# Performance work log

Hardware: AMD Instinct MI355X
Metric: run time of the kernel (lower is better)

## Reference

```python
import math
import jax
import jax.numpy as jnp
from jax import lax

D_MODEL = 1024
BATCH = 4
SEQ = 8192
DEPTH = 4
DEC_BATCH = 16
DEC_SEQ = 64
PAST_LEN = 4096

CHUNK = 64
N_MIXERS = 4
Q_BLOCK = 128
NORM_EPS = 1e-6
ROPE_THETA = 10000.0
NEG_INF = -1e30
D_FF = 4 * D_MODEL

S5_GROUP = 16
S5_GROUPS = D_MODEL // S5_GROUP
S5_STATE = 64
S5_SCAN_BLOCK = 128
S5_DT_MIN = 1e-3
S5_DT_MAX = 1e-1

DIFF_HEADS = 8
DIFF_DH = D_MODEL // (2 * DIFF_HEADS)
DIFF_LAYER = 1
LAMBDA_INIT = 0.8 - 0.6 * math.exp(-0.3 * DIFF_LAYER)

MLA_HEADS = 16
MLA_Q_RANK = 256
MLA_KV_RANK = 128
MLA_NOPE = 64
MLA_ROPE = 32
MLA_V = 64
MLA_SCALE = (MLA_NOPE + MLA_ROPE) ** -0.5

SGU_CHUNK = 128
SGU_WIDTH = 2 * D_MODEL
SGU_GROUPS = 8
SGU_GDIM = SGU_WIDTH // SGU_GROUPS


def rmsnorm(x, g):
    xf = x.astype(jnp.float32)
    y = xf * lax.rsqrt(jnp.mean(xf * xf, axis=-1, keepdims=True) + NORM_EPS)
    return (y * g.astype(jnp.float32)).astype(x.dtype)


def modulate(x, g, shift, scale):
    return rmsnorm(x, g) * (1.0 + scale[:, None, :]) + shift[:, None, :]


def rope(x, pos):
    half = x.shape[-1] // 2
    inv_freq = ROPE_THETA ** (-jnp.arange(half, dtype=jnp.float32) / half)
    ang = pos.astype(jnp.float32)[:, None] * inv_freq[None, :]
    cos = jnp.cos(ang)[:, None, :]
    sin = jnp.sin(ang)[:, None, :]
    xf = x.astype(jnp.float32)
    x1, x2 = xf[..., :half], xf[..., half:]
    return jnp.concatenate([x1 * cos - x2 * sin, x1 * sin + x2 * cos], axis=-1).astype(x.dtype)


def block_causal_sweep(fn, q_parts, seq_len):
    nb = seq_len // Q_BLOCK
    key_chunk = jnp.arange(seq_len) // CHUNK

    def to_blocks(a):
        return jnp.moveaxis(a.reshape((a.shape[0], nb, Q_BLOCK) + a.shape[2:]), 1, 0)

    def body(args):
        j, qs = args
        q_chunk = (j * Q_BLOCK + jnp.arange(Q_BLOCK)) // CHUNK
        mask = key_chunk[None, :] <= q_chunk[:, None]
        return fn(qs, mask)

    out = lax.map(body, (jnp.arange(nb), tuple(to_blocks(a) for a in q_parts)))
    out = jnp.moveaxis(out, 0, 1)
    return out.reshape((out.shape[0], seq_len) + out.shape[3:])


def _lin_combine(e1, e2):
    a1, b1 = e1
    a2, b2 = e2
    return a1 * a2, a2 * b1 + b2


def s5_mixer(h, h0_re, h0_im, a_re, a_im, b_re, b_im, c_re, c_im, d, log_dt, w_glu_a, w_glu_b):
    B, L, _ = h.shape
    f32 = jnp.float32
    lam = lax.complex(a_re.astype(f32), a_im.astype(f32))
    dt = jnp.exp(log_dt.astype(f32))[:, None]
    a_bar = jnp.exp(lam * dt)
    b_bar = ((a_bar - 1.0) / lam)[..., None] * lax.complex(b_re.astype(f32), b_im.astype(f32))
    c_mat = lax.complex(c_re.astype(f32), c_im.astype(f32))
    u = h.astype(f32).reshape(B, L, S5_GROUPS, S5_GROUP)
    if h0_re is None:
        h0 = jnp.zeros((B, S5_GROUPS, S5_STATE), jnp.complex64)
    else:
        h0 = lax.complex(h0_re.astype(f32), h0_im.astype(f32))
    T = S5_SCAN_BLOCK if L % S5_SCAN_BLOCK == 0 else L
    ub = jnp.moveaxis(u.reshape(B, L // T, T, S5_GROUPS, S5_GROUP), 1, 0)

    def block(hc, u_blk):
        bu = jnp.einsum('gpc,btgc->btgp', b_bar, u_blk.astype(jnp.complex64))
        bu = bu.at[:, 0].add(a_bar * hc)
        a = jnp.broadcast_to(a_bar, bu.shape)
        _, hs = lax.associative_scan(_lin_combine, (a, bu), axis=1)
        y = jnp.real(jnp.einsum('gcp,btgp->btgc', c_mat, hs))
        return hs[:, -1], y

    h_last, ys = lax.scan(block, h0, ub)
    y = jnp.moveaxis(ys, 0, 1).reshape(B, L, D_MODEL) + d.astype(f32) * h.astype(f32)
    z = jax.nn.gelu(y).astype(h.dtype)
    out = (z @ w_glu_a) * jax.nn.sigmoid(z @ w_glu_b)
    return out, jnp.real(h_last).astype(h.dtype), jnp.imag(h_last).astype(h.dtype)


def diff_core(q, k, v, lam, mask):
    s = jnp.einsum('bqhcd,bkhcd->bhcqk', q, k, preferred_element_type=jnp.float32) * (DIFF_DH ** -0.5)
    if mask is not None:
        s = jnp.where(mask, s, NEG_INF)
    p = jax.nn.softmax(s, axis=-1)
    a = p[:, :, 0] - lam * p[:, :, 1]
    return jnp.einsum('bhqk,bkhe->bqhe', a, v).astype(v.dtype)


def diff_attn_mixer(h, pos, cache_k, cache_v, w_qkv, lq1, lk1, lq2, lk2, g_sub, w_o):
    B, L, _ = h.shape
    q, k, v = jnp.split(h @ w_qkv, 3, axis=-1)
    q = rope(q.reshape(B, L, 2 * DIFF_HEADS, DIFF_DH), pos).reshape(B, L, DIFF_HEADS, 2, DIFF_DH)
    k = rope(k.reshape(B, L, 2 * DIFF_HEADS, DIFF_DH), pos).reshape(B, L, DIFF_HEADS, 2, DIFF_DH)
    v = v.reshape(B, L, DIFF_HEADS, 2 * DIFF_DH)
    f32 = jnp.float32
    lam = (jnp.exp(jnp.sum(lq1.astype(f32) * lk1.astype(f32)))
           - jnp.exp(jnp.sum(lq2.astype(f32) * lk2.astype(f32))) + LAMBDA_INIT)
    if cache_k is None:
        o = block_causal_sweep(lambda qs, m: diff_core(qs[0], k, v, lam, m), (q,), L)
    else:
        P = cache_k.shape[1]
        k_all = jnp.concatenate([cache_k.reshape(B, P, DIFF_HEADS, 2, DIFF_DH), k], axis=1)
        v_all = jnp.concatenate([cache_v, v], axis=1)
        o = diff_core(q, k_all, v_all, lam, None)
    o = rmsnorm(o, g_sub) * (1.0 - LAMBDA_INIT)
    out = o.reshape(B, L, D_MODEL) @ w_o
    return out, k.reshape(B, L, DIFF_HEADS, 2 * DIFF_DH), v


def mla_core(q_nope, q_rope, k_nope, k_rope, v, mask):
    s = (jnp.einsum('bqhn,bkhn->bhqk', q_nope, k_nope, preferred_element_type=jnp.float32)
         + jnp.einsum('bqhe,bke->bhqk', q_rope, k_rope, preferred_element_type=jnp.float32)) * MLA_SCALE
    if mask is not None:
        s = jnp.where(mask, s, NEG_INF)
    p = jax.nn.softmax(s, axis=-1)
    return jnp.einsum('bhqk,bkhv->bqhv', p, v).astype(v.dtype)


def mla_mixer(h, pos, cache_ckv, cache_krope, w_dq, g_q, w_uq, w_dkv, g_kv, w_uk, w_uv, w_o):
    B, L, _ = h.shape
    q = (rmsnorm(h @ w_dq, g_q) @ w_uq).reshape(B, L, MLA_HEADS, MLA_NOPE + MLA_ROPE)
    q_nope = q[..., :MLA_NOPE]
    q_rope = rope(q[..., MLA_NOPE:], pos)
    kv = h @ w_dkv
    ckv = rmsnorm(kv[..., :MLA_KV_RANK], g_kv)
    krope = rope(kv[..., None, MLA_KV_RANK:], pos)[:, :, 0]
    if cache_ckv is None:
        ckv_all, krope_all = ckv, krope
    else:
        ckv_all = jnp.concatenate([cache_ckv, ckv], axis=1)
        krope_all = jnp.concatenate([cache_krope, krope], axis=1)
    k_nope = jnp.einsum('bkr,rhn->bkhn', ckv_all, w_uk)
    v = jnp.einsum('bkr,rhv->bkhv', ckv_all, w_uv)
    if cache_ckv is None:
        o = block_causal_sweep(lambda qs, m: mla_core(qs[0], qs[1], k_nope, krope_all, v, m),
                               (q_nope, q_rope), L)
    else:
        o = mla_core(q_nope, q_rope, k_nope, krope_all, v, None)
    out = o.reshape(B, L, MLA_HEADS * MLA_V) @ w_o
    return out, ckv, krope


def sgu_mixer(h, w_in, g_v, w_s, b_s, w_out):
    B, L, _ = h.shape
    u, v = jnp.split(jax.nn.gelu(h @ w_in), 2, axis=-1)
    v = rmsnorm(v, g_v)
    T = min(L, SGU_CHUNK)
    vb = v.reshape(B, L // T, T, SGU_GROUPS, SGU_GDIM)
    w = jnp.tril(w_s[:, :T, :T])
    sv = jnp.einsum('gts,bnsgd->bntgd', w, vb) + b_s[:, :T].T[:, :, None]
    out = (u * sv.reshape(B, L, SGU_WIDTH)) @ w_out
    return out, v


def sq_relu_mlp(h, w_up, w_down):
    return jnp.square(jax.nn.relu(h @ w_up)) @ w_down


def run_trunk(x, c, pos, past, p):
    new = {}
    cond = jax.nn.silu(c)
    for i in range(DEPTH):
        mod = cond @ p['w_ada'][i] + p['b_ada'][i]
        sh1, sc1, gt1, sh2, sc2, gt2 = jnp.split(mod, 6, axis=-1)
        h = modulate(x, p['g_mix'][i], sh1, sc1)
        kind = i % N_MIXERS
        if kind == 0:
            h0_re = None if past is None else past['s5_re']
            h0_im = None if past is None else past['s5_im']
            out, new['s5_re'], new['s5_im'] = s5_mixer(
                h, h0_re, h0_im, p['s5_a_re'], p['s5_a_im'], p['s5_b_re'], p['s5_b_im'],
                p['s5_c_re'], p['s5_c_im'], p['s5_d'], p['s5_log_dt'], p['s5_w_glu_a'], p['s5_w_glu_b'])
        elif kind == 1:
            ck = None if past is None else past['diff_k']
            cv = None if past is None else past['diff_v']
            out, new['diff_k'], new['diff_v'] = diff_attn_mixer(
                h, pos, ck, cv, p['diff_w_qkv'], p['diff_lambda_q1'], p['diff_lambda_k1'],
                p['diff_lambda_q2'], p['diff_lambda_k2'], p['diff_g_sub'], p['diff_w_o'])
        elif kind == 2:
            cc = None if past is None else past['mla_ckv']
            cr = None if past is None else past['mla_krope']
            out, new['mla_ckv'], new['mla_krope'] = mla_mixer(
                h, pos, cc, cr, p['mla_w_dq'], p['mla_g_q'], p['mla_w_uq'], p['mla_w_dkv'],
                p['mla_g_kv'], p['mla_w_uk'], p['mla_w_uv'], p['mla_w_o'])
        else:
            out, new['sgu_v'] = sgu_mixer(h, p['sgu_w_in'], p['sgu_g_v'], p['sgu_w_s'],
                                          p['sgu_b_s'], p['sgu_w_out'])
        x = x + (1.0 + gt1)[:, None, :] * out
        h = modulate(x, p['g_ffn'][i], sh2, sc2)
        x = x + (1.0 + gt2)[:, None, :] * sq_relu_mlp(h, p['w_up'][i], p['w_down'][i])
    return rmsnorm(x, p['g_final']), new


def setup_inputs(seed: int = 0) -> dict:
    key = jax.random.key(seed)
    keys = list(jax.random.split(key, 64))
    f32 = jnp.float32
    counter = [0]

    def nxt():
        k = keys[counter[0]]
        counter[0] += 1
        return k

    def nrm(shape, scale=1.0):
        return jax.random.normal(nxt(), shape, f32) * scale

# ... rest of the reference not shown
```

## Files before the change

kernel.hip:

```cpp
#include <hip/hip_runtime.h>
#include <hip/hip_cooperative_groups.h>
#include <stdint.h>
#include <stdio.h>
namespace cg = cooperative_groups;

#ifndef MK_SINGLE
#define MK_SINGLE 1
#endif

typedef unsigned short bf16_t;
typedef __attribute__((ext_vector_type(8))) short bf16x8;
typedef __attribute__((ext_vector_type(4))) short s16x4;
typedef __attribute__((ext_vector_type(4))) unsigned u32x4;
typedef __attribute__((ext_vector_type(16))) float f32x16;
typedef __bf16 bf2_t __attribute__((ext_vector_type(2)));
typedef float fl2_t __attribute__((ext_vector_type(2)));
#define DI __device__ __forceinline__
#define MFMA(a, b, c) __builtin_amdgcn_mfma_f32_32x32x16_bf16((a), (b), (c), 0, 0, 0)

constexpr int NTP = 32768, NTS = 1024, NT = 33792;
constexpr int SLK = 4160;
constexpr int KROWS = 99328;
constexpr float NORM_EPS = 1e-6f;
constexpr float LAMBDA_INIT = 0.35550906759096933f;
// ... 50 lines not shown
}
DI bf16_t f2bf(float a) { return (bf16_t)(pack2(a, 0.f) & 0xffffu); }
DI float bf2f(bf16_t v) { return __uint_as_float(((unsigned)v) << 16); }
DI float gelu_t(float x) {
  float u = 0.7978845608028654f * (x + 0.044715f * x * x * x);
  float t = 1.f - 2.f / (__expf(2.f * u) + 1.f);
  return 0.5f * x * (1.f + t);
}
DI float sigmoid_f(float x) { return 1.f / (1.f + __expf(-x)); }
DI int batch_of(int row) { return row < NTP ? (row >> 13) : 4 + ((row - NTP) >> 6); }
DI int pos_of(int row) { return row < NTP ? (row & 8191) : 4096 + ((row - NTP) & 63); }
DI int krow_of(int row) { return row < NTP ? row : NTP + ((row - NTP) >> 6) * SLK + 4096 + ((row - NTP) & 63); }
DI void rope_cs(int pos, float invf, float& c, float& s) {
  double t = (double)pos * (double)invf * 0.15915494309189535;
  t -= __builtin_rint(t);
  float ft = (float)t;
  c = __builtin_amdgcn_cosf(ft);
  s = __builtin_amdgcn_sinf(ft);
}
DI float wave_sum(float v) {
#pragma unroll
  for (int o = 32; o > 0; o >>= 1) v += __shfl_xor(v, o);
  return v;
}

DI unsigned xcc_id_() { return (unsigned)__builtin_amdgcn_s_getreg((3 << 11) | 20) & 0xFu; }
struct DynQ {
  unsigned* ctr; int G, per, nq, items, x0, pass, x;
};
DI DynQ dynq_init(const P& p, int qid, int items) {
  DynQ q; q.ctr = (unsigned*)(p.ws + W_CTRL) + 4096 + qid * 64; q.G = gridDim.x; q.nq = ((q.G & 7) == 0) ? 8 : 1; q.per = q.G / q.nq;
  q.items = items; q.x0 = (int)(xcc_id_() & 7u) % q.nq; q.pass = 0; q.x = q.x0; return q;
}
DI int dynq_pop(DynQ& q, int* s_slot) {
  for (;;) {
    if (q.pass >= q.nq) return -1;
    if (threadIdx.x == 0) *s_slot = (int)atomicAdd(&q.ctr[q.x * 8], 1u);
    __syncthreads();
    const int j = *s_slot;
    __syncthreads();
    const int it = (j / q.per) * q.G + q.x * q.per + (j % q.per);
    if (it < q.items) return it;
    ++q.pass; q.x = (q.x0 + q.pass) % q.nq;
  }
}


constexpr int LST = 72;
template <class AF, class BF, class EPI>
DI void gemm_tile(bf16_t* smem, AF af, BF bf, int nkt, EPI epi) {
  const int tid = threadIdx.x, lane = tid & 63, wave = tid >> 6;
  const int wm = wave >> 1, wn = wave & 1, r = lane & 31, h = lane >> 5;
  bf16_t* sA = smem;
  bf16_t* sB = smem + 2 * 128 * LST;
  f32x16 acc[2][2];
#pragma unroll
  for (int a = 0; a < 2; ++a)
#pragma unroll
    for (int b = 0; b < 2; ++b)
#pragma unroll
      for (int i = 0; i < 16; ++i) acc[a][b][i] = 0.f;
  const int lr = tid >> 3, lc = (tid & 7) * 8;
  u32x4 ra[4], rb[4];
#pragma unroll
  for (int i = 0; i < 4; ++i) {
    ra[i] = *(const u32x4*)(af(lr + 32 * i, 0) + lc);
    rb[i] = *(const u32x4*)(bf(lr + 32 * i, 0) + lc);
  }
#pragma unroll
  for (int i = 0; i < 4; ++i) {
    *(u32x4*)(sA + (lr + 32 * i) * LST + lc) = ra[i];
    *(u32x4*)(sB + (lr + 32 * i) * LST + lc) = rb[i];
  }
  __syncthreads();
  for (int kt = 0; kt < nkt; ++kt) {
    const bool more = (kt + 1 < nkt);
    if (more) {
#pragma unroll
      for (int i = 0; i < 4; ++i) {
        ra[i] = *(const u32x4*)(af(lr + 32 * i, kt + 1) + lc);
        rb[i] = *(const u32x4*)(bf(lr + 32 * i, kt + 1) + lc);
      }
    }
    __builtin_amdgcn_sched_barrier(0);
    const bf16_t* pa = sA + (kt & 1) * 128 * LST + (wm * 64 + r) * LST + h * 8;
    const bf16_t* pb = sB + (kt & 1) * 128 * LST + (wn * 64 + r) * LST + h * 8;
#pragma unroll
    for (int ks = 0; ks < 4; ++ks) {
      bf16x8 a0 = *(const bf16x8*)(pa + ks * 16);
      bf16x8 a1 = *(const bf16x8*)(pa + 32 * LST + ks * 16);
      bf16x8 b0 = *(const bf16x8*)(pb + ks * 16);
      bf16x8 b1 = *(const bf16x8*)(pb + 32 * LST + ks * 16);
      acc[0][0] = MFMA(a0, b0, acc[0][0]);
      acc[0][1] = MFMA(a0, b1, acc[0][1]);
      acc[1][0] = MFMA(a1, b0, acc[1][0]);
      acc[1][1] = MFMA(a1, b1, acc[1][1]);
    }
    if (more) {
      const int nb = ((kt + 1) & 1) * 128 * LST;
#pragma unroll
      for (int i = 0; i < 4; ++i) {
        *(u32x4*)(sA + nb + (lr + 32 * i) * LST + lc) = ra[i];
        *(u32x4*)(sB + nb + (lr + 32 * i) * LST + lc) = rb[i];
      }
    }
    __syncthreads();
  }
#pragma unroll
  for (int mi = 0; mi < 2; ++mi)
#pragma unroll
    for (int g = 0; g < 4; ++g) {
      float4 v0 = {acc[mi][0][4 * g], acc[mi][0][4 * g + 1], acc[mi][0][4 * g + 2], acc[mi][0][4 * g + 3]};
      float4 v1 = {acc[mi][1][4 * g], acc[mi][1][4 * g + 1], acc[mi][1][4 * g + 2], acc[mi][1][4 * g + 3]};
      epi(wm * 64 + mi * 32 + 8 * g + 4 * h, wn * 64 + r, v0, v1);
      __builtin_amdgcn_sched_barrier(0);
    }
}


DI int vperm_key(int key) { const int q = (key >> 2) & 3; const int q2 = ((q & 1) << 1) | (q >> 1); return (key & ~15) | (q2 << 2); }

DI void conv_k_slice(const P& p, long t0, int n) {
  const float* ck = p.in[6];
  bf16_t* Kb = (bf16_t*)(p.ws + W_BIG + B_KB);
  for (int i = 0; i < n; ++i) {
    const long idx = t0 + (long)i * 256 + threadIdx.x;
    if (idx < 16l * 4096 * 128) {
      const long rowc = idx >> 7; const int c8 = (int)(idx & 127) * 8;
      const int b = (int)(rowc >> 12), jk = (int)(rowc & 4095);
      const float4 a = *(const float4*)(ck + rowc * 1024 + c8), bq = *(const float4*)(ck + rowc * 1024 + c8 + 4);
      uint4 o = {pack2(a.x, a.y), pack2(a.z, a.w), pack2(bq.x, bq.y), pack2(bq.z, bq.w)};
      *(uint4*)(Kb + ((long)NTP + (long)b * SLK + jk) * 1024 + c8) = o;
    }
  }
}
DI void conv_v_slice(const P& p, long t0, int n) {
  const float* cv = p.in[7];
  bf16_t* VT = (bf16_t*)(p.ws + W_BIG + B_VTD);
  for (int i = 0; i < n; ++i) {
    const long idx = t0 + (long)i * 256 + threadIdx.x;
    if (idx < 16l * 512 * 1024) {
      const int hd = (int)(idx & 1023); const long t = idx >> 10;
      const int kg = (int)(t & 511), b = (int)(t >> 9);
      const float* src = cv + ((long)b * 4096 + kg * 8) * 1024 + hd;
      const float v0 = src[0], v1 = src[1024], v2 = src[2048], v3 = src[3072], v4 = src[4096], v5 = src[5120], v6 = src[6144], v7 = src[7168];
      bf16_t* vd = VT + 4l * 1024 * 8192 + (long)b * 1024 * SLK + (long)hd * SLK;
      *(uint2*)(vd + vperm_key(kg * 8)) = make_uint2(pack2(v0, v1), pack2(v2, v3));
      *(uint2*)(vd + vperm_key(kg * 8 + 4)) = make_uint2(pack2(v4, v5), pack2(v6, v7));
    }
  }
}


template <class EPI>
DI void gemm_tile256(bf16_t* smem, const bf16_t* __restrict__ Ab, int lda, const bf16_t* __restrict__ Bb, int ldb, int nkt, EPI epi) {
  const int tid = threadIdx.x, lane = tid & 63, wave = tid >> 6;
  const int wm = wave >> 1, wn = wave & 1, r = lane & 31, h = lane >> 5;
  bf16_t* sA = smem;
  bf16_t* sB = smem + 256 * LST;
  f32x16 acc[4][2];
#pragma unroll
  for (int a = 0; a < 4; ++a)
#pragma unroll
    for (int b = 0; b < 2; ++b)
#pragma unroll
      for (int i = 0; i < 16; ++i) acc[a][b][i] = 0.f;
  const int lr = tid >> 3, lc = (tid & 7) * 8;
  u32x4 rg[12];
  unsigned offa = (unsigned)(lr * lda + lc), offb = (unsigned)(lr * ldb + lc);
  const unsigned sta = 32u * lda, stb = 32u * ldb;
#pragma unroll
  for (int i = 0; i < 8; ++i) rg[i] = *(const u32x4*)(Ab + (offa + i * sta));
#pragma unroll
  for (int i = 0; i < 4; ++i) rg[8 + i] = *(const u32x4*)(Bb + (offb + i * stb));
  for (int kt = 0; kt < nkt; ++kt) {
    __syncthreads();
#pragma unroll
    for (int i = 0; i < 8; ++i) *(u32x4*)(sA + (lr + 32 * i) * LST + lc) = rg[i];
#pragma unroll
    for (int i = 0; i < 4; ++i) *(u32x4*)(sB + (lr + 32 * i) * LST + lc) = rg[8 + i];
    __syncthreads();
    if (kt + 1 < nkt) {
      offa += 64u; offb += 64u;
#pragma unroll
      for (int i = 0; i < 8; ++i) rg[i] = *(const u32x4*)(Ab + (offa + i * sta));
#pragma unroll
      for (int i = 0; i < 4; ++i) rg[8 + i] = *(const u32x4*)(Bb + (offb + i * stb));
    }
    __builtin_amdgcn_sched_barrier(0);
    const bf16_t* pa = sA + (wm * 128 + r) * LST + h * 8;
    const bf16_t* pb = sB + (wn * 64 + r) * LST + h * 8;
#pragma unroll
    for (int ks = 0; ks < 4; ++ks) {
      const bf16x8 b0 = *(const bf16x8*)(pb + ks * 16);
      const bf16x8 b1 = *(const bf16x8*)(pb + 32 * LST + ks * 16);
#pragma unroll
      for (int mi = 0; mi < 4; ++mi) {
        const bf16x8 a = *(const bf16x8*)(pa + mi * 32 * LST + ks * 16);
        acc[mi][0] = MFMA(a, b0, acc[mi][0]);
        acc[mi][1] = MFMA(a, b1, acc[mi][1]);
      }
    }
  }
  __syncthreads();
#pragma unroll
  for (int mi = 0; mi < 4; ++mi)
#pragma unroll
    for (int g = 0; g < 4; ++g) {
      float4 v0 = {acc[mi][0][4 * g], acc[mi][0][4 * g + 1], acc[mi][0][4 * g + 2], acc[mi][0][4 * g + 3]};
      float4 v1 = {acc[mi][1][4 * g], acc[mi][1][4 * g + 1], acc[mi][1][4 * g + 2], acc[mi][1][4 * g + 3]};
      epi(wm * 128 + mi * 32 + 8 * g + 4 * h, wn * 64 + r, v0, v1);
      __builtin_amdgcn_sched_barrier(0);
    }
}

template <bool SPLIT, class EPI>
DI void run_gemm256(const P& p, int qid, bf16_t* smem, const bf16_t* A, int lda, const bf16_t* B, int ldb, int mtiles, int ntiles, int nkt, EPI epi, int sidejob = 0) {
  const int T = mtiles * ntiles, G = gridDim.x;
  int full = T, S = 1;
  if (SPLIT) {
    const int R = T % G;
    if (R > 0) {
      full = T - R;
      S = 16;
      while (S > 1 && (S * R > G || S > nkt)) S >>= 1;
    }
  }
  const int items = full + (T - full) * S;
  __shared__ int s_git;
  DynQ dq = dynq_init(p, qid, items);
  for (;;) {
    const int it = dynq_pop(dq, &s_git);
    if (it < 0) break;
    int t = it, k0 = 0, nk = nkt; bool part = false;
    if (it >= full) { const int j = it - full; t = full + j / S; nk = nkt / S; k0 = (j % S) * nk; part = (S > 1); }
    const int mt = t / ntiles, nt = t % ntiles;
    const bf16_t* a0 = A + (long)mt * 256 * lda + k0 * 64;
    const bf16_t* b0 = B + (long)nt * 128 * ldb + k0 * 64;
    gemm_tile256(smem, a0, lda, b0, ldb, nk,
                 [=](int row0, int col, float4 v0, float4 v1) { epi(mt * 256 + row0, nt * 128 + col, v0, v1, part); });
    if (sidejob == 1) conv_k_slice(p, (long)it * 2048, 8);
    else if (sidejob == 2 && it < 1024) conv_v_slice(p, (long)it * 8192, 32);
  }
}

DI float f4get(const float4& v, int j) { return j == 0 ? v.x : (j == 1 ? v.y : (j == 2 ? v.z : v.w)); }

template <class F>
DI void prep_w(bf16_t* dst, int K, int N, int ld, F colsrc) {
  const long total = (long)N * (K / 8);
  for (long idx = (long)blockIdx.x * 256 + threadIdx.x; idx < total; idx += (long)gridDim.x * 256) {
    const int n = (int)(idx % N);
    const int kg = (int)(idx / N);
    const float* s = colsrc(n);
    uint4 o = {0u, 0u, 0u, 0u};
    if (s) {
      s += (long)kg * 8 * ld;
      float v0 = s[0], v1 = s[(long)ld], v2 = s[2l * ld], v3 = s[3l * ld], v4 = s[4l * ld], v5 = s[5l * ld], v6 = s[6l * ld], v7 = s[7l * ld];
      o.x = pack2(v0, v1); o.y = pack2(v2, v3); o.z = pack2(v4, v5); o.w = pack2(v6, v7);
    }
    *(uint4*)(dst + (long)n * K + kg * 8) = o;
  }
}

DI void phase0(const P& p, float* smf) {
  unsigned char* ws = p.ws;
  const int gt = blockIdx.x * 256 + threadIdx.x, gs = gridDim.x * 256;
  {
    float* modp = (float*)(ws + W_MODP);
    __shared__ int s_qmp;
    DynQ dq = dynq_init(p, 24, 768);
    for (;;) {
      const int it = dynq_pop(dq, &s_qmp);
      if (it < 0) break;
      const int kc = it / 96, ch = it % 96;
      __syncthreads();
      for (int e = threadIdx.x; e < 20 * 128; e += 256) {
        const int m = e >> 7, k = e & 127;
        const float c = (m < 4) ? p.in[2][m * 1024 + kc * 128 + k] : p.in[3][(m - 4) * 1024 + kc * 128 + k];
        smf[k * 20 + m] = c / (1.f + __expf(-c));
      }
      __syncthreads();
      const int n = ch * 256 + threadIdx.x;
      const int layer = n / 6144, col = n % 6144;
      const float* w = p.in[10] + ((long)(layer * 1024 + kc * 128)) * 6144 + col;
      float acc[20];
#pragma unroll
      for (int m = 0; m < 20; ++m) acc[m] = 0.f;
      for (int k = 0; k < 128; ++k) {
        const float wv = w[(long)k * 6144];
#pragma unroll
        for (int m = 0; m < 20; ++m) acc[m] += smf[k * 20 + m] * wv;
      }
#pragma unroll
      for (int m = 0; m < 20; ++m) modp[(long)(kc * 20 + m) * 24576 + n] = acc[m];
    }
  }
  {
    float2* ap = (float2*)(ws + W_AP);
    for (int idx = gt; idx < 64 * 65 * 64; idx += gs) {
      const int g = idx / (65 * 64), tau = (idx / 64) % 65, pp = idx & 63;
      const float dt = expf(p.in[24][g]);
      const float are = p.in[17][g * 64 + pp], aim = p.in[18][g * 64 + pp];
      const float mag = expf(are * dt * (float)tau);
      double t = (double)aim * (double)dt * (double)tau * 0.15915494309189535;
      t -= __builtin_rint(t);
      const float ft = (float)t;
      ap[idx] = make_float2(mag * __builtin_amdgcn_cosf(ft), mag * __builtin_amdgcn_sinf(ft));
    }
    float2* bb = (float2*)(ws + W_BBAR);
    for (int idx = gt; idx < 64 * 64 * 16; idx += gs) {
      const int g = idx / 1024, pp = (idx >> 4) & 63;
      const float dt = expf(p.in[24][g]);
      const float are = p.in[17][g * 64 + pp], aim = p.in[18][g * 64 + pp];
      const float mag = expf(are * dt);
      double t = (double)aim * (double)dt * 0.15915494309189535;
      t -= __builtin_rint(t);
      const float ft = (float)t;
      const float nr = mag * __builtin_amdgcn_cosf(ft) - 1.f, ni = mag * __builtin_amdgcn_sinf(ft);
      const float den = are * are + aim * aim;
      const float qr = (nr * are + ni * aim) / den, qi = (ni * are - nr * aim) / den;
      const float br = p.in[19][idx], bi = p.in[20][idx];
      bb[idx] = make_float2(qr * br - qi * bi, qr * bi + qi * br);
    }
  }
  if (gt == 0) {
    float s1 = 0.f, s2 = 0.f;
    for (int i = 0; i < 64; ++i) { s1 += p.in[28][i] * p.in[29][i]; s2 += p.in[30][i] * p.in[31][i]; }
    *(float*)(ws + W_LAM) = expf(s1) - expf(s2) + LAMBDA_INIT;
  }
  {
    bf16_t* w1 = (bf16_t*)(ws + W_WS1);
    bf16_t* w2 = (bf16_t*)(ws + W_WS2);
    const float* wsrc = p.in[44];
    for (int idx = gt; idx < 8 * 128 * 128; idx += gs) {
      const int g = idx >> 14, t = (idx >> 7) & 127, s = idx & 127;
      w1[idx] = f2bf(s <= t ? wsrc[idx] : 0.f);
      const int tt = t & 63, ss = s & 63;
      w2[idx] = f2bf(((t >> 6) == (s >> 6) && ss <= tt) ? wsrc[(g * 128 + tt) * 128 + ss] : 0.f);
    }
  }
#ifndef REP_W
#define REP_W 1
#endif
#pragma unroll 1
  for (int rep = 0; rep < REP_W; ++rep) {
  for (int l = 0; l < 4; ++l) {
    const float* up = p.in[14] + (long)l * 1024 * 4096;
    prep_w((bf16_t*)(ws + W_WUP) + (long)l * 4096 * 1024, 1024, 4096, 4096, [=](int n) { return up + n; });
    const float* dn = p.in[15] + (long)l * 4096 * 1024;
    prep_w((bf16_t*)(ws + W_WDN) + (long)l * 1024 * 4096, 4096, 1024, 1024, [=](int n) { return dn + n; });
  }
  {
    const float* ga = p.in[25]; const float* gb = p.in[26];
    prep_w((bf16_t*)(ws + W_GLU), 1024, 2048, 1024, [=](int n) { const int sp = n >> 6, w = n & 63; return ((w < 32) ? ga : gb) + sp * 32 + (w & 31); });
    const float* s = p.in[27];
    prep_w((bf16_t*)(ws + W_QKV), 1024, 3072, 3072, [=](int n) { return s + n; });
    const float* s2 = p.in[33];
    prep_w((bf16_t*)(ws + W_DWO), 1024, 1024, 1024, [=](int n) { return s2 + n; });
    const float* dq = p.in[34];
    prep_w((bf16_t*)(ws + W_MD), 1024, 256, 256, [=](int n) { return dq + n; });
    const float* dkv = p.in[37];
    prep_w((bf16_t*)(ws + W_MD) + 256 * 1024, 1024, 256, 160, [=](int n) -> const float* {
      if (n < 128) return dkv + n;
      const int w = n - 128;
      if (w < 16) return dkv + 128 + w;
      if (w >= 32 && w < 48) return dkv + 144 + (w - 32);
      return nullptr;
    });
    const float* uq = p.in[36];
    prep_w((bf16_t*)(ws + W_MUQ), 256, 1536, 1536, [=](int n) {
      if (n < 1024) return uq + (n >> 6) * 96 + (n & 63);
      const int sp = (n - 1024) >> 6, w = (n - 1024) & 63, half = w >> 5, ix = w & 31;
      const int head = sp * 2 + (ix >> 4), i = ix & 15;
      return uq + head * 96 + 64 + half * 16 + i;
    });
    const float* uk = p.in[39]; const float* uv = p.in[40];
    prep_w((bf16_t*)(ws + W_MUKV), 128, 2048, 1024, [=](int n) { return n < 1024 ? uk + n : uv + (n - 1024); });
    const float* mwo = p.in[41];
    prep_w((bf16_t*)(ws + W_MWO), 1024, 1024, 1024, [=](int n) { return mwo + n; });
    const float* sin_ = p.in[42];
    prep_w((bf16_t*)(ws + W_SIN), 1024, 4096, 4096, [=](int n) { return sin_ + n; });
    const float* sout = p.in[46];
    prep_w((bf16_t*)(ws + W_SOUT), 2048, 1024, 1024, [=](int n) { return sout + n; });
  }
  }
}

DI void phase1(const P& p) {
  unsigned char* ws = p.ws;
  const int gt = blockIdx.x * 256 + threadIdx.x, gs = gridDim.x * 256;
  {
    const float* modp = (const float*)(ws + W_MODP);
    float* mod = (float*)(ws + W_MOD);
    for (int idx = gt; idx < 20 * 24576; idx += gs) {
// ... 95 lines not shown
  bf16_t* HG = (bf16_t*)(ws + W_BIG + B_HG);
  const int gt = blockIdx.x * 256 + threadIdx.x, gs = gridDim.x * 256;
  for (int idx = gt; idx < 64 * 20 * 64; idx += gs) {
    const int g = idx / 1280, bb = (idx >> 6) % 20, pp = idx & 63;
    const float2 a = ap[(g * 65 + 64) * 64 + pp];
    if (bb < 4) {
      float hr = 0.f, hi = 0.f;
#pragma unroll 8
      for (int k = 0; k < 128; ++k) {
        const long n = (long)g * 640 + bb * 128 + k;
        HG[n * 1152 + 1024 + pp] = f2bf(hr);
        HG[n * 1152 + 1088 + pp] = f2bf(hi);
        const float sr = sloc[n * 128 + pp], si = sloc[n * 128 + 64 + pp];
        const float nr = a.x * hr - a.y * hi + sr, ni = a.x * hi + a.y * hr + si;
        hr = nr; hi = ni;
      }
      p.out[O_S5RP + (bb * 64 + g) * 64 + pp] = hr;
      p.out[O_S5IP + (bb * 64 + g) * 64 + pp] = hi;
    } else {
      const int b = bb - 4;
      const long n = (long)g * 640 + 512 + b;
      float hr = p.in[4][(b * 64 + g) * 64 + pp], hi = p.in[5][(b * 64 + g) * 64 + pp];
      HG[n * 1152 + 1024 + pp] = f2bf(hr);
      HG[n * 1152 + 1088 + pp] = f2bf(hi);
      const float sr = sloc[n * 128 + pp], si = sloc[n * 128 + 64 + pp];
      p.out[O_S5RS + (b * 64 + g) * 64 + pp] = a.x * hr - a.y * hi + sr;
      p.out[O_S5IS + (b * 64 + g) * 64 + pp] = a.x * hi + a.y * hr + si;
    }
  }
}

DI const float* mod_ptr(const P& p, int layer, int k) { return (const float*)(p.ws + W_MOD) + layer * 6144 + k * 1024; }

DI void phase_s5a(const P& p, bf16_t* smem) {
  const bf16_t* HG = (const bf16_t*)(p.ws + W_BIG + B_HG);
  const bf16_t* ME = (const bf16_t*)(p.ws + W_MEND);
  float* sloc = (float*)(p.ws + W_BIG + B_SLOC);
  __shared__ int s_q5a;
  DynQ dq = dynq_init(p, 23, 64 * 5);
  for (;;) {
    const int t = dynq_pop(dq, &s_q5a);
    if (t < 0) break;
    const int g = t / 5, mi = t % 5;
    const bf16_t* a0 = HG + (long)(g * 640 + mi * 128) * 1152;
    const bf16_t* b0 = ME + (long)g * 128 * 1024;
    float* o = sloc + (long)(g * 640 + mi * 128) * 128;
    gemm_tile(smem, [=](int r, int kt) { return a0 + (long)r * 1152 + kt * 64; }, [=](int r, int kt) { return b0 + (long)r * 1024 + kt * 64; }, 16,
              [=](int row0, int col, float4 v0, float4 v1) {
#pragma unroll
                for (int j = 0; j < 4; ++j) {
                  o[(long)(row0 + j) * 128 + col] = f4get(v0, j);
                  o[(long)(row0 + j) * 128 + col + 32] = f4get(v1, j);
                }
              });
  }
}

DI void phase_s5b(const P& p, bf16_t* smem) {
  const bf16_t* HG = (const bf16_t*)(p.ws + W_BIG + B_HG);
  const bf16_t* E = (const bf16_t*)(p.ws + W_E);
  const bf16_t* CH = (const bf16_t*)(p.ws + W_CH);
  bf16_t* Z = (bf16_t*)(p.ws + W_BIG + B_Z);
  __shared__ int s_q5b;
  DynQ dq = dynq_init(p, 20, 64 * 5 * 8);
  for (;;) {
    const int t = dynq_pop(dq, &s_q5b);
    if (t < 0) break;
    const int j = 7 - t / 320, g = (t % 320) / 5, mi = t % 5;
    const int nE = 2 * j + 2;
    const bf16_t* a0 = HG + (long)(g * 640 + mi * 128) * 1152;
    const bf16_t* e0 = E + (long)g * 16 * 2048;
    const bf16_t* c0 = CH + ((long)g * 1024 + j * 128) * 128;
    gemm_tile(smem,
              [=](int r, int kt) { const int k = kt < nE ? kt : 16 + kt - nE; return a0 + (long)r * 1152 + k * 64; },
              [=](int r, int kt) -> const bf16_t* {
                if (kt < nE) { const int tt = 8 * j + (r >> 4), co = r & 15; return e0 + co * 2048 + (63 - tt) * 16 + kt * 64; }
                return c0 + (long)r * 128 + (kt - nE) * 64;
              },
              nE + 2,
              [=](int row0, int col, float4 v0, float4 v1) {
#pragma unroll
                for (int q = 0; q < 4; ++q) {
                  const int n = mi * 128 + row0 + q;
                  if (n < 528) {
                    const int c0_ = col, c1_ = col + 32;
                    const long tok0 = (long)n * 64 + 8 * j + (c0_ >> 4), tok1 = (long)n * 64 + 8 * j + (c1_ >> 4);
                    Z[tok0 * 1024 + g * 16 + (c0_ & 15)] = f2bf(gelu_t(f4get(v0, q)));
                    Z[tok1 * 1024 + g * 16 + (c1_ & 15)] = f2bf(gelu_t(f4get(v1, q)));
                  }
                }
              });
  }
}

template <class EPI>
DI void run_gemm(const P& p, int qid, bf16_t* smem, const bf16_t* A, int lda, const bf16_t* B, int ldb, int mtiles, int ntiles, int nkt, EPI epi) {
  __shared__ int s_git2;
  DynQ dq = dynq_init(p, qid, mtiles * ntiles);
  for (;;) {
    const int t = dynq_pop(dq, &s_git2);
    if (t < 0) break;
    const int mt = t / ntiles, nt = t % ntiles;
    const bf16_t* a0 = A + (long)mt * 128 * lda;
    const bf16_t* b0 = B + (long)nt * 128 * ldb;
    gemm_tile(smem, [=](int r, int kt) { return a0 + (long)r * lda + kt * 64; }, [=](int r, int kt) { return b0 + (long)r * ldb + kt * 64; }, nkt,
              [=](int row0, int col, float4 v0, float4 v1) { epi(mt * 128 + row0, nt * 128 + col, v0, v1); });
  }
}

DI void resid_add(const P& p, const float* gate, int row0, int col, float4 v0, float4 v1, bool part) {
  const float* gb = gate + (long)batch_of(row0) * 24576;
  const float g0 = 1.f + gb[col], g1 = 1.f + gb[col + 32];
  if (part) {
#pragma unroll
    for (int j = 0; j < 4; ++j) {
      float* x = p.out + (long)(row0 + j) * 1024;
      atomicAdd(x + col, g0 * f4get(v0, j));
      atomicAdd(x + col + 32, g1 * f4get(v1, j));
    }
  } else {
#pragma unroll
    for (int j = 0; j < 4; ++j) {
      float* x = p.out + (long)(row0 + j) * 1024;
      x[col] += g0 * f4get(v0, j);
      x[col + 32] += g1 * f4get(v1, j);
    }
  }
}

DI void phase_glu(const P& p, bf16_t* smem) {
  const float* gate = mod_ptr(p, 0, 2);
  run_gemm256<false>(p, 12, smem, (const bf16_t*)(p.ws + W_BIG + B_Z), 1024, (const bf16_t*)(p.ws + W_GLU), 1024, 132, 16, 16,
           [=](int row0, int col, float4 v0, float4 v1, bool) {
             const int oc = (col >> 6) * 32 + (col & 31);
             const float g0 = 1.f + gate[(long)batch_of(row0) * 24576 + oc];
#pragma unroll
             for (int j = 0; j < 4; ++j) {
               float* x = p.out + (long)(row0 + j) * 1024 + oc;
               *x += g0 * f4get(v0, j) * sigmoid_f(f4get(v1, j));
             }
           });
}

DI void phase_mlp_up(const P& p, bf16_t* smem, int layer) {
  bf16_t* act = (bf16_t*)(p.ws + W_BIG + B_ACT);
  run_gemm256<false>(p, layer, smem, (const bf16_t*)(p.ws + W_H), 1024, (const bf16_t*)(p.ws + W_WUP) + (long)layer * 4096 * 1024, 1024, 132, 32, 16,
           [=](int row0, int col, float4 v0, float4 v1, bool) {
#pragma unroll
             for (int j = 0; j < 4; ++j) {
               const float a = fmaxf(f4get(v0, j), 0.f), b = fmaxf(f4get(v1, j), 0.f);
               act[(long)(row0 + j) * 4096 + col] = f2bf(a * a);
               act[(long)(row0 + j) * 4096 + col + 32] = f2bf(b * b);
             }
           }, layer == 0 ? 1 : 0);
}

DI void phase_mlp_down(const P& p, bf16_t* smem, int layer) {
  const float* gate = mod_ptr(p, layer, 5);
  run_gemm256<true>(p, 4 + layer, smem, (const bf16_t*)(p.ws + W_BIG + B_ACT), 4096, (const bf16_t*)(p.ws + W_WDN) + (long)layer * 1024 * 4096, 4096, 132, 8, 64,
           [=](int row0, int col, float4 v0, float4 v1, bool part) { resid_add(p, gate, row0, col, v0, v1, part); }, layer == 0 ? 2 : 0);
}

DI void phase_proj_resid(const P& p, bf16_t* smem, const bf16_t* A, int K, const bf16_t* B, int layer) {
  const float* gate = mod_ptr(p, layer, 2);
  run_gemm256<true>(p, 8 + layer, smem, A, K, B, K, 132, 8, K / 64, [=](int row0, int col, float4 v0, float4 v1, bool part) { resid_add(p, gate, row0, col, v0, v1, part); });
}

DI void store_t4(bf16_t* dst, float4 v) { *(uint2*)dst = make_uint2(pack2(v.x, v.y), pack2(v.z, v.w)); }

DI void phase_qkv(const P& p, bf16_t* smem) {
  unsigned char* big = p.ws + W_BIG;
  bf16_t* Qb = (bf16_t*)(big + B_QB);
  bf16_t* Kb = (bf16_t*)(big + B_KB);
  bf16_t* VT = (bf16_t*)(big + B_VTD);
  const float qscale = 0.125f * L2E;
  run_gemm(p, 14, smem, (const bf16_t*)(p.ws + W_H), 1024, (const bf16_t*)(p.ws + W_QKV), 1024, 264, 24, 16,
           [=](int row0, int col, float4 v0, float4 v1) {
             const int region = col >> 10;
             if (region < 2) {
               const int d = col & 31;
               const float invf = exp2f(-(float)d * (13.287712379549449f / 32.f));
#pragma unroll
               for (int j = 0; j < 4; ++j) {
                 const int row = row0 + j;
                 float c, s;
                 rope_cs(pos_of(row), invf, c, s);
                 const float x1 = f4get(v0, j), x2 = f4get(v1, j);
                 const float o1 = x1 * c - x2 * s, o2 = x1 * s + x2 * c;
                 if (region == 0) {
                   Qb[(long)row * 1024 + col] = f2bf(o1 * qscale);
                   Qb[(long)row * 1024 + col + 32] = f2bf(o2 * qscale);
                 } else {
                   const int kc = col - 1024;
                   float* ko = (row < NTP) ? p.out + O_DKP + (long)row * 1024 : p.out + O_DKS + (long)(row - NTP) * 1024;
                   ko[kc] = o1; ko[kc + 32] = o2;
                   const long kr = krow_of(row);
                   Kb[kr * 1024 + kc] = f2bf(o1);
                   Kb[kr * 1024 + kc + 32] = f2bf(o2);
                 }
               }
             } else {
               const int vc = col - 2048;
#pragma unroll
               for (int j = 0; j < 4; ++j) {
                 const int row = row0 + j;
                 float* vo = (row < NTP) ? p.out + O_DVP + (long)row * 1024 : p.out + O_DVS + (long)(row - NTP) * 1024;
                 vo[vc] = f4get(v0, j); vo[vc + 32] = f4get(v1, j);
               }
               long base; int Lk, key;
               if (row0 < NTP) { const int b = row0 >> 13; key = row0 & 8191; Lk = 8192; base = (long)b * 1024 * 8192; }
               else { const int b = (row0 - NTP) >> 6; key = 4096 + ((row0 - NTP) & 63); Lk = SLK; base = 4l * 1024 * 8192 + (long)b * 1024 * SLK; }
               store_t4(VT + base + (long)vc * Lk + vperm_key(key), v0);
               store_t4(VT + base + (long)(vc + 32) * Lk + vperm_key(key), v1);
             }
           });
}

DI void phase_mla_down(const P& p, bf16_t* smem) {
  unsigned char* big = p.ws + W_BIG;
  float* raw = (float*)(big + B_RAW);
  bf16_t* KR = (bf16_t*)(big + B_KR);
  run_gemm(p, 16, smem, (const bf16_t*)(p.ws + W_H), 1024, (const bf16_t*)(p.ws + W_MD), 1024, 264, 4, 16,
           [=](int row0, int col, float4 v0, float4 v1) {
             if (col < 384) {
#pragma unroll
               for (int j = 0; j < 4; ++j) {
                 raw[(long)(row0 + j) * 384 + col] = f4get(v0, j);
                 raw[(long)(row0 + j) * 384 + col + 32] = f4get(v1, j);
               }
             } else if (col < 400) {
               const int i = col - 384;
               const float invf = exp2f(-(float)i * (13.287712379549449f / 16.f));
#pragma unroll
               for (int j = 0; j < 4; ++j) {
                 const int row = row0 + j;
                 float c, s;
                 rope_cs(pos_of(row), invf, c, s);
                 const float x1 = f4get(v0, j), x2 = f4get(v1, j);
                 const float o1 = x1 * c - x2 * s, o2 = x1 * s + x2 * c;
                 float* ko = (row < NTP) ? p.out + O_KRP + (long)row * 32 : p.out + O_KRS + (long)(row - NTP) * 32;
                 ko[i] = o1; ko[16 + i] = o2;
                 const long kr = krow_of(row);
                 KR[kr * 32 + i] = f2bf(o1); KR[kr * 32 + 16 + i] = f2bf(o2);
               }
             }
           });
  {
    bf16_t* CKV = (bf16_t*)(big + B_CKV);
    const float* cc = p.in[8]; const float* cr = p.in[9];
    const long gt = (long)blockIdx.x * 256 + threadIdx.x, gs = (long)gridDim.x * 256;
    for (long idx = gt; idx < 16l * 4096 * 16; idx += gs) {
      const long rowc = idx >> 4; const int c8 = (int)(idx & 15) * 8;
      const int b = (int)(rowc >> 12), jk = (int)(rowc & 4095);
      const float4 a = *(const float4*)(cc + rowc * 128 + c8), bq = *(const float4*)(cc + rowc * 128 + c8 + 4);
      uint4 o = {pack2(a.x, a.y), pack2(a.z, a.w), pack2(bq.x, bq.y), pack2(bq.z, bq.w)};
      *(uint4*)(CKV + ((long)NTP + (long)b * SLK + jk) * 128 + c8) = o;
    }
    for (long idx = gt; idx < 16l * 4096 * 4; idx += gs) {
      const long rowc = idx >> 2; const int c8 = (int)(idx & 3) * 8;
      const int b = (int)(rowc >> 12), jk = (int)(rowc & 4095);
      const float4 a = *(const float4*)(cr + rowc * 32 + c8), bq = *(const float4*)(cr + rowc * 32 + c8 + 4);
      uint4 o = {pack2(a.x, a.y), pack2(a.z, a.w), pack2(bq.x, bq.y), pack2(bq.z, bq.w)};
      *(uint4*)(KR + ((long)NTP + (long)b * SLK + jk) * 32 + c8) = o;
    }
  }
}

DI void phase_mla_norm(const P& p) {
  unsigned char* big = p.ws + W_BIG;
  const float* raw = (const float*)(big + B_RAW);
  bf16_t* CQ = (bf16_t*)(big + B_CQ);
  bf16_t* CKV = (bf16_t*)(big + B_CKV);
  const int lane = threadIdx.x & 63;
  const int wv = blockIdx.x * 4 + (threadIdx.x >> 6), nwv = gridDim.x * 4;
  const float4 gq = *(const float4*)(p.in[35] + lane * 4);
  const float2 gk = *(const float2*)(p.in[38] + lane * 2);
  for (int row = wv; row < NT; row += nwv) {
    const float4 q = *(const float4*)(raw + (long)row * 384 + lane * 4);
    const float2 k = *(const float2*)(raw + (long)row * 384 + 256 + lane * 2);
    const float sq = wave_sum(q.x * q.x + q.y * q.y + q.z * q.z + q.w * q.w);
    const float sk = wave_sum(k.x * k.x + k.y * k.y);
    const float rq = rsqrtf(sq * (1.f / 256.f) + NORM_EPS), rk = rsqrtf(sk * (1.f / 128.f) + NORM_EPS);
    *(uint2*)(CQ + (long)row * 256 + lane * 4) = make_uint2(pack2(q.x * rq * gq.x, q.y * rq * gq.y), pack2(q.z * rq * gq.z, q.w * rq * gq.w));
    const float c0 = k.x * rk * gk.x, c1 = k.y * rk * gk.y;
    float* co = (row < NTP) ? p.out + O_CKP + (long)row * 128 : p.out + O_CKS + (long)(row - NTP) * 128;
    *(float2*)(co + lane * 2) = make_float2(c0, c1);
    *(unsigned*)(CKV + (long)krow_of(row) * 128 + lane * 2) = pack2(c0, c1);
  }
}

DI void phase_mla_up(const P& p, bf16_t* smem) {
  unsigned char* big = p.ws + W_BIG;
  bf16_t* QM = (bf16_t*)(big + B_QM);
  bf16_t* KN = (bf16_t*)(big + B_KN);
  bf16_t* VT = (bf16_t*)(big + B_VTM);
  const float qscale = 0.10206207261596577f * L2E;
  run_gemm(p, 17, smem, (const bf16_t*)(big + B_CQ), 256, (const bf16_t*)(p.ws + W_MUQ), 256, 264, 12, 4,
           [=](int row0, int col, float4 v0, float4 v1) {
             if (col < 1024) {
               const int o = (col >> 6) * 96 + (col & 63);
#pragma unroll
               for (int j = 0; j < 4; ++j) {
                 QM[(long)(row0 + j) * 1536 + o] = f2bf(f4get(v0, j) * qscale);
                 QM[(long)(row0 + j) * 1536 + o + 32] = f2bf(f4get(v1, j) * qscale);
               }
             } else {
               const int sp = (col - 1024) >> 6, ix = col & 31;
// ... 515 lines not shown
```

Baseline: 9.176 ms.

## Switch main GEMM tile to 16x16x32 MFMA and move K-cache conversion to down-proj

Rewrites the 256x128 GEMM tile's inner loop to use 16x16x32 bf16 MFMA with an 8x4 accumulator grid per wave. The LDS row stride becomes 80 elements to change the bank-conflict pattern, and the epilogue index mapping is updated to match. The K-cache bf16 conversion side job moves from the MLP up-projection to the down-projection phase, where it runs alongside the V conversion in larger slices. This shifts where that conversion work overlaps and changes register use, MFMA issue granularity and LDS read patterns in the hottest GEMM.

```diff
diff --git a/kernel.hip b/kernel.hip
--- a/kernel.hip
+++ b/kernel.hip
@@ -226,19 +226,22 @@
 }
 
 
+typedef __attribute__((ext_vector_type(4))) float f32x4;
+#define MFMA16(a, b, c) __builtin_amdgcn_mfma_f32_16x16x32_bf16((a), (b), (c), 0, 0, 0)
+constexpr int LS2 = 80;
 template <class EPI>
 DI void gemm_tile256(bf16_t* smem, const bf16_t* __restrict__ Ab, int lda, const bf16_t* __restrict__ Bb, int ldb, int nkt, EPI epi) {
   const int tid = threadIdx.x, lane = tid & 63, wave = tid >> 6;
-  const int wm = wave >> 1, wn = wave & 1, r = lane & 31, h = lane >> 5;
+  const int wm = wave >> 1, wn = wave & 1, l15 = lane & 15, quad = lane >> 4;
   bf16_t* sA = smem;
-  bf16_t* sB = smem + 256 * LST;
-  f32x16 acc[4][2];
-#pragma unroll
-  for (int a = 0; a < 4; ++a)
-#pragma unroll
-    for (int b = 0; b < 2; ++b)
-#pragma unroll
-      for (int i = 0; i < 16; ++i) acc[a][b][i] = 0.f;
+  bf16_t* sB = smem + 256 * LS2;
+  f32x4 acc[8][4];
+#pragma unroll
+  for (int a = 0; a < 8; ++a)
+#pragma unroll
+    for (int b = 0; b < 4; ++b)
+#pragma unroll
+      for (int i = 0; i < 4; ++i) acc[a][b][i] = 0.f;
   const int lr = tid >> 3, lc = (tid & 7) * 8;
   u32x4 rg[12];
   unsigned offa = (unsigned)(lr * lda + lc), offb = (unsigned)(lr * ldb + lc);
@@ -250,9 +253,9 @@
   for (int kt = 0; kt < nkt; ++kt) {
     __syncthreads();
 #pragma unroll
-    for (int i = 0; i < 8; ++i) *(u32x4*)(sA + (lr + 32 * i) * LST + lc) = rg[i];
-#pragma unroll
-    for (int i = 0; i < 4; ++i) *(u32x4*)(sB + (lr + 32 * i) * LST + lc) = rg[8 + i];
+    for (int i = 0; i < 8; ++i) *(u32x4*)(sA + (lr + 32 * i) * LS2 + lc) = rg[i];
+#pragma unroll
+    for (int i = 0; i < 4; ++i) *(u32x4*)(sB + (lr + 32 * i) * LS2 + lc) = rg[8 + i];
     __syncthreads();
     if (kt + 1 < nkt) {
       offa += 64u; offb += 64u;
@@ -262,28 +265,30 @@
       for (int i = 0; i < 4; ++i) rg[8 + i] = *(const u32x4*)(Bb + (offb + i * stb));
     }
     __builtin_amdgcn_sched_barrier(0);
-    const bf16_t* pa = sA + (wm * 128 + r) * LST + h * 8;
-    const bf16_t* pb = sB + (wn * 64 + r) * LST + h * 8;
-#pragma unroll
-    for (int ks = 0; ks < 4; ++ks) {
-      const bf16x8 b0 = *(const bf16x8*)(pb + ks * 16);
-      const bf16x8 b1 = *(const bf16x8*)(pb + 32 * LST + ks * 16);
-#pragma unroll
-      for (int mi = 0; mi < 4; ++mi) {
-        const bf16x8 a = *(const bf16x8*)(pa + mi * 32 * LST + ks * 16);
-        acc[mi][0] = MFMA(a, b0, acc[mi][0]);
-        acc[mi][1] = MFMA(a, b1, acc[mi][1]);
+    const bf16_t* pa = sA + (wm * 128 + l15) * LS2 + quad * 8;
+    const bf16_t* pb = sB + (wn * 64 + l15) * LS2 + quad * 8;
+#pragma unroll
+    for (int ks = 0; ks < 2; ++ks) {
+      bf16x8 bfr[4];
+#pragma unroll
+      for (int ni = 0; ni < 4; ++ni) bfr[ni] = *(const bf16x8*)(pb + ni * 16 * LS2 + ks * 32);
+#pragma unroll
+      for (int mi = 0; mi < 8; ++mi) {
+        const bf16x8 a = *(const bf16x8*)(pa + mi * 16 * LS2 + ks * 32);
+#pragma unroll
+        for (int ni = 0; ni < 4; ++ni) acc[mi][ni] = MFMA16(a, bfr[ni], acc[mi][ni]);
+        if ((mi & 3) == 3) __builtin_amdgcn_sched_barrier(0);
       }
     }
   }
   __syncthreads();
 #pragma unroll
-  for (int mi = 0; mi < 4; ++mi)
-#pragma unroll
-    for (int g = 0; g < 4; ++g) {
-      float4 v0 = {acc[mi][0][4 * g], acc[mi][0][4 * g + 1], acc[mi][0][4 * g + 2], acc[mi][0][4 * g + 3]};
-      float4 v1 = {acc[mi][1][4 * g], acc[mi][1][4 * g + 1], acc[mi][1][4 * g + 2], acc[mi][1][4 * g + 3]};
-      epi(wm * 128 + mi * 32 + 8 * g + 4 * h, wn * 64 + r, v0, v1);
+  for (int mi = 0; mi < 8; ++mi)
+#pragma unroll
+    for (int pr = 0; pr < 2; ++pr) {
+      float4 v0 = {acc[mi][pr][0], acc[mi][pr][1], acc[mi][pr][2], acc[mi][pr][3]};
+      float4 v1 = {acc[mi][pr + 2][0], acc[mi][pr + 2][1], acc[mi][pr + 2][2], acc[mi][pr + 2][3]};
+      epi(wm * 128 + mi * 16 + quad * 4, wn * 64 + pr * 16 + l15, v0, v1);
       __builtin_amdgcn_sched_barrier(0);
     }
 }
@@ -313,8 +318,7 @@
     const bf16_t* b0 = B + (long)nt * 128 * ldb + k0 * 64;
     gemm_tile256(smem, a0, lda, b0, ldb, nk,
                  [=](int row0, int col, float4 v0, float4 v1) { epi(mt * 256 + row0, nt * 128 + col, v0, v1, part); });
-    if (sidejob == 1) conv_k_slice(p, (long)it * 2048, 8);
-    else if (sidejob == 2 && it < 1024) conv_v_slice(p, (long)it * 8192, 32);
+    if (sidejob == 2 && it < 1024) { conv_v_slice(p, (long)it * 8192, 32); conv_k_slice(p, (long)it * 8192, 32); }
   }
 }
 
@@ -716,7 +720,7 @@
                act[(long)(row0 + j) * 4096 + col] = f2bf(a * a);
                act[(long)(row0 + j) * 4096 + col + 32] = f2bf(b * b);
              }
-           }, layer == 0 ? 1 : 0);
+           });
 }
 
 DI void phase_mlp_down(const P& p, bf16_t* smem, int layer) {
```

Measured after the change: 9.087 ms. About the same (-1.0%).
